# Kernel tuning notes

Measured on AMD Instinct MI355X. Metric: run time of the kernel, lower is better.

The kernel has to match this reference:

```python
import math
import jax
import jax.numpy as jnp
from jax import lax

D_MODEL = 2048
BATCH = 2
SEQ = 16384
DEPTH = 2
DEC_BATCH = 32
DEC_SEQ = 64
PAST_LEN = 4096

CHUNK = 64
N_EVEN = (DEPTH + 1) // 2
N_ODD = DEPTH // 2
D_FF = 5632
ALPHA = (2 * DEPTH) ** 0.25
BETA = (8 * DEPTH) ** -0.25
LN_EPS = 1e-5
RMS_EPS = 1e-6
POOL_WINDOWS = (2, 4, 8, 16)
POOL_GROUPS = len(POOL_WINDOWS)
POOL_CH = 384
POOL_WIDTH = POOL_GROUPS * POOL_CH
POOL_HIST = max(POOL_WINDOWS) - 1
SSM_WIDTH = D_MODEL - POOL_WIDTH
SSM_GROUP_CH = 16
SSM_GROUPS = SSM_WIDTH // SSM_GROUP_CH
SSM_STATE = 64
DT_MIN = 0.001
DT_MAX = 0.1
MLA_HEADS = 16
Q_LORA = 512
KV_LORA = 256
QK_NOPE = 64
QK_ROPE = 32
V_HEAD = 64
MLA_WIDTH = MLA_HEADS * V_HEAD
MLA_IN = Q_LORA + KV_LORA + QK_ROPE
ATTN_SCALE = (QK_NOPE + QK_ROPE) ** -0.5
ROPE_THETA = 10000.0
Q_BLOCK = 128
SG_CHUNK = 128
SG_GROUPS = 8
SG_WIDTH = D_MODEL - MLA_WIDTH
SG_CH = SG_WIDTH // SG_GROUPS
ODD_IN = MLA_IN + 2 * SG_WIDTH
NEG_INF = -1e30


def layer_norm(x, g, b):
    xf = x.astype(jnp.float32)
    mu = jnp.mean(xf, axis=-1, keepdims=True)
    var = jnp.mean(jnp.square(xf - mu), axis=-1, keepdims=True)
    return ((xf - mu) * lax.rsqrt(var + LN_EPS)).astype(x.dtype) * g + b


def rms_norm(x, g):
    xf = x.astype(jnp.float32)
    return (xf * lax.rsqrt(jnp.mean(xf * xf, axis=-1, keepdims=True) + RMS_EPS)).astype(x.dtype) * g


def swiglu_ffn(x, w1, w3, w2):
    return (jax.nn.silu(x @ w1) * (x @ w3)) @ w2


def rotary(x, pos):
    half = QK_ROPE // 2
    inv = ROPE_THETA ** (-jnp.arange(half, dtype=jnp.float32) / half)
    ang = pos.astype(jnp.float32)[:, None] * inv[None, :]
    shape = (1, x.shape[1]) + (1,) * (x.ndim - 3) + (half,)
    cos = jnp.cos(ang).reshape(shape)
    sin = jnp.sin(ang).reshape(shape)
    xf = x.astype(jnp.float32)
    x1, x2 = xf[..., :half], xf[..., half:]
    return jnp.concatenate([x1 * cos - x2 * sin, x2 * cos + x1 * sin], axis=-1).astype(x.dtype)


def pool_mixer(u, hist, pos0, w_pool, pool_scale):
    nb, s, _ = u.shape
    full = jnp.concatenate([hist, u], axis=1)
    cs = jnp.cumsum(full.astype(jnp.float32), axis=1)
    cs = jnp.concatenate([jnp.zeros((nb, 1, POOL_WIDTH), jnp.float32), cs], axis=1)
    t = jnp.arange(s)
    means = []
    for g, w in enumerate(POOL_WINDOWS):
        sl = slice(g * POOL_CH, (g + 1) * POOL_CH)
        hi = cs[:, POOL_HIST + 1:POOL_HIST + 1 + s, sl]
        lo = cs[:, POOL_HIST + 1 - w:POOL_HIST + 1 - w + s, sl]
        cnt = jnp.minimum(pos0 + t + 1, w).astype(jnp.float32)
        means.append((hi - lo) / cnt[None, :, None])
    mean = jnp.stack(means, axis=2).astype(u.dtype)
    d = mean - u.reshape(nb, s, POOL_GROUPS, POOL_CH)
    out = jnp.einsum('bsgc,gcd->bsgd', d, w_pool) * pool_scale
    return out.reshape(nb, s, POOL_WIDTH), full[:, -POOL_HIST:]


def _ssm_combine(e1, e2):
    ar, ai, br, bi = e1
    cr, ci, dr, di = e2
    return (cr * ar - ci * ai, cr * ai + ci * ar,
            cr * br - ci * bi + dr, cr * bi + ci * br + di)


def s5_mixer(u, h_re, h_im, lam_re, lam_im, log_dt, b_re, b_im, c_re, c_im, d_skip, w_glu, b_glu):
    nb, s, _ = u.shape
    f32 = jnp.float32
    uf = u.astype(f32).reshape(nb, s, SSM_GROUPS, SSM_GROUP_CH)
    dt = jnp.exp(log_dt.astype(f32))[:, None]
    lr = lam_re.astype(f32)
    li = lam_im.astype(f32)
    mag = jnp.exp(lr * dt)
    ab_re = mag * jnp.cos(li * dt)
    ab_im = mag * jnp.sin(li * dt)
    den = lr * lr + li * li
    nr = ab_re - 1.0
    co_re = (nr * lr + ab_im * li) / den
    co_im = (ab_im * lr - nr * li) / den
    br = b_re.astype(f32)
    bi = b_im.astype(f32)
    bb_re = co_re[..., None] * br - co_im[..., None] * bi
    bb_im = co_re[..., None] * bi + co_im[..., None] * br
    bu_re = jnp.einsum('bsgc,gpc->bsgp', uf, bb_re)
    bu_im = jnp.einsum('bsgc,gpc->bsgp', uf, bb_im)
    if h_re is not None:
        hr = h_re.astype(f32)
        hi = h_im.astype(f32)
        bu_re = bu_re.at[:, 0].add(ab_re * hr - ab_im * hi)
        bu_im = bu_im.at[:, 0].add(ab_re * hi + ab_im * hr)
    a_re = jnp.broadcast_to(ab_re, bu_re.shape)
    a_im = jnp.broadcast_to(ab_im, bu_im.shape)
    _, _, x_re, x_im = lax.associative_scan(_ssm_combine, (a_re, a_im, bu_re, bu_im), axis=1)
    y = (jnp.einsum('bsgp,gcp->bsgc', x_re, c_re.astype(f32))
         - jnp.einsum('bsgp,gcp->bsgc', x_im, c_im.astype(f32))
         + d_skip.astype(f32).reshape(SSM_GROUPS, SSM_GROUP_CH) * uf)
    y = y.reshape(nb, s, SSM_WIDTH).astype(u.dtype)
    g = jax.nn.gelu(y)
    out = g * jax.nn.sigmoid(g @ w_glu + b_glu)
    return out, x_re[:, -1].astype(u.dtype), x_im[:, -1].astype(u.dtype)


def mla_project(z, pos, g_q, g_kv, w_uq):
    cq = z[..., :Q_LORA]
    ckv = z[..., Q_LORA:Q_LORA + KV_LORA]
    kpe = z[..., Q_LORA + KV_LORA:MLA_IN]
    q = jnp.einsum('bsr,rhd->bshd', rms_norm(cq, g_q), w_uq)
    q_nope = q[..., :QK_NOPE]
    q_pe = rotary(q[..., QK_NOPE:], pos)
    c_kv = rms_norm(ckv, g_kv)
    k_pe = rotary(kpe, pos)
    return q_nope, q_pe, c_kv, k_pe


def mla_attend_prompt(q_nope, q_pe, c_kv, k_pe, w_uk, w_uv):
    nb, s = q_nope.shape[:2]
    k_nope = jnp.einsum('btr,rhd->bthd', c_kv, w_uk)
    v = jnp.einsum('btr,rhd->bthd', c_kv, w_uv)
    key_chunk = jnp.arange(s) // CHUNK
    nblk = s // Q_BLOCK
    qn = q_nope.reshape(nb, nblk, Q_BLOCK, MLA_HEADS, QK_NOPE).transpose(1, 0, 2, 3, 4)
    qp = q_pe.reshape(nb, nblk, Q_BLOCK, MLA_HEADS, QK_ROPE).transpose(1, 0, 2, 3, 4)

    def block(args):
        qn_b, qp_b, i = args
        sc = (jnp.einsum('bqhd,bthd->bhqt', qn_b, k_nope)
              + jnp.einsum('bqhd,btd->bhqt', qp_b, k_pe)).astype(jnp.float32) * ATTN_SCALE
        q_chunk = (i * Q_BLOCK + jnp.arange(Q_BLOCK)) // CHUNK
        mask = key_chunk[None, :] <= q_chunk[:, None]
        p = jax.nn.softmax(jnp.where(mask, sc, NEG_INF), axis=-1).astype(v.dtype)
        return jnp.einsum('bhqt,bthd->bqhd', p, v)

    out = lax.map(block, (qn, qp, jnp.arange(nblk)))
    return out.transpose(1, 0, 2, 3, 4).reshape(nb, s, MLA_WIDTH)


def mla_attend_sample(q_nope, q_pe, c_all, kpe_all, q_pos, k_pos, w_uk, w_uv):
    nb, s = q_nope.shape[:2]
    q_lat = jnp.einsum('bshd,rhd->bshr', q_nope, w_uk)
    sc = (jnp.einsum('bshr,btr->bhst', q_lat, c_all)
          + jnp.einsum('bshd,btd->bhst', q_pe, kpe_all)).astype(jnp.float32) * ATTN_SCALE
    mask = (k_pos // CHUNK)[None, :] <= (q_pos // CHUNK)[:, None]
    p = jax.nn.softmax(jnp.where(mask, sc, NEG_INF), axis=-1).astype(c_all.dtype)
    o_lat = jnp.einsum('bhst,btr->bshr', p, c_all)
    out = jnp.einsum('bshr,rhd->bshd', o_lat, w_uv)
    return out.reshape(nb, s, MLA_WIDTH)


def sgu_mixer(z, g_v, b_v, w_s, b_s):
    nb, s, _ = z.shape
    u = z[..., :SG_WIDTH]
    v = layer_norm(z[..., SG_WIDTH:], g_v, b_v)
    L = min(s, SG_CHUNK)
    vc = v.reshape(nb, s // L, L, SG_GROUPS, SG_CH)
    w = w_s[:, :L, :L] * jnp.tril(jnp.ones((L, L), w_s.dtype))
    mixed = jnp.einsum('gts,bnsgc->bntgc', w, vc) + b_s[:, :L].T[None, None, :, :, None]
    return u * mixed.reshape(nb, s, SG_WIDTH), v


def trunk(x, past_len, pool_hist, ssm_re, ssm_im, ckv_cache, kpe_cache, P):
    nb, s, _ = x.shape
    pos = past_len + jnp.arange(s, dtype=jnp.int32)
    pools, sres, sims, ckvs, kpes, sgvs = [], [], [], [], [], []
    for layer in range(DEPTH):
        ffn1 = swiglu_ffn(x, P['ffn1_w1'][layer], P['ffn1_w3'][layer], P['ffn1_w2'][layer])
        x = layer_norm(ALPHA * x + 0.5 * ffn1, P['ln_g'][layer, 0], P['ln_b'][layer, 0])
        i = layer // 2
        if layer % 2 == 0:
            z = x @ P['w_in_e'][i]
            hist = jnp.zeros((nb, POOL_HIST, POOL_WIDTH), x.dtype) if pool_hist is None else pool_hist[i]
            a_out, new_hist = pool_mixer(z[..., :POOL_WIDTH], hist, past_len, P['pool_w'][i], P['pool_scale'][i])
            h_re = None if ssm_re is None else ssm_re[i]
            h_im = None if ssm_im is None else ssm_im[i]
            b_out, s_re, s_im = s5_mixer(z[..., POOL_WIDTH:], h_re, h_im, P['ssm_lam_re'][i], P['ssm_lam_im'][i],
                                         P['ssm_log_dt'][i], P['ssm_b_re'][i], P['ssm_b_im'][i], P['ssm_c_re'][i],
                                         P['ssm_c_im'][i], P['ssm_d'][i], P['ssm_w_glu'][i], P['ssm_b_glu'][i])
            mix = jnp.concatenate([a_out, b_out], axis=-1) @ P['w_out_e'][i]
            pools.append(new_hist)
            sres.append(s_re)
# ... rest of the reference not shown
```

## Files before the change

kernel.hip:

```cpp
#include <hip/hip_runtime.h>
#include <cstdio>
#include <cstdint>

#define LAS __attribute__((address_space(3)))
#define GAS __attribute__((address_space(1)))
typedef unsigned short bf16_t;
typedef short bf16x8 __attribute__((ext_vector_type(8)));
typedef short s16x4 __attribute__((ext_vector_type(4)));
typedef float f32x4 __attribute__((ext_vector_type(4)));
typedef float f32x16 __attribute__((ext_vector_type(16)));
typedef unsigned u32x4 __attribute__((ext_vector_type(4)));
typedef unsigned u32x2 __attribute__((ext_vector_type(2)));

constexpr int DM = 2048, SEQ = 16384, MP = 2 * SEQ, MS = 32 * 64, MT = MP + MS, FF = 5632;
constexpr float ALPHA = 1.4142135623730951f;
constexpr float LN_EPS = 1e-5f, RMS_EPS = 1e-6f;
constexpr float C2 = 0.10206207261596575f * 1.4426950408889634f;
constexpr int NW = 8;

constexpr size_t O_YP = 0, O_YS = 67108864, O_POOLP = 71303168, O_SREP = 71349248, O_SIMP = 71353344, O_CKVP = 71357440, O_KPEP = 79746048,
                 O_POOLS = 80794624, O_SRES = 81531904, O_SIMS = 81597440, O_CKVS = 81662976, O_KPES = 82187264, O_SGVS = 82252800;

constexpr size_t MiB = 1u << 20;
constexpr size_t WS_CTL = 0, CTL_ZERO_BYTES = 32768;
constexpr size_t WS_ROPE = 1 * MiB, WS_KTAB = 3 * MiB, WS_A64 = 5 * MiB;
constexpr size_t WS_WUP = 8 * MiB, WS_WDN = 184 * MiB;
constexpr size_t WS_WINE = 272 * MiB, WS_WOUTE = 280 * MiB, WS_WINO = 288 * MiB, WS_WOUTO = 300 * MiB, WS_WMIXS = 308 * MiB, WS_AEXPK = 328 * MiB, WS_AEXPV = 336 * MiB,
                 WS_WQLAT = 344 * MiB, WS_WPOOL = 348 * MiB, WS_WUQ = 350 * MiB, WS_WKV = 352 * MiB, WS_WUQN = 353 * MiB, WS_WGLU = 354 * MiB, WS_WSG = 355 * MiB;
constexpr size_t WS_BT1 = 356 * MiB, WS_BT2 = 372 * MiB;
constexpr size_t WS_XB = 444 * MiB;
constexpr size_t WS_SCR = 580 * MiB;
constexpr size_t WS_H = WS_SCR;
constexpr size_t WS_ZP = 580 * MiB, WS_DP = 682 * MiB, WS_UP = 784 * MiB, WS_S1 = 838 * MiB, WS_GACT = 850 * MiB;
constexpr size_t WS_ZQ = 580 * MiB, WS_ZC = 648 * MiB, WS_ZK = 682 * MiB, WS_UB = 688 * MiB, WS_VPRE = 756 * MiB, WS_VB = 824 * MiB, WS_CQN = 892 * MiB, WS_CKVB = 926 * MiB,
                 WS_KPEB = 942 * MiB, WS_AS = 756 * MiB;
constexpr size_t WS_HISTB = 886 * MiB;
constexpr size_t WS_PART = 954 * MiB;
constexpr size_t WS_KP = 580 * MiB;
constexpr size_t WS_QP = 8 * MiB, WS_QS = 104 * MiB, WS_VP = 184 * MiB, WS_KXS = 356 * MiB;
constexpr size_t WS_END = 1024 * MiB;

constexpr int CW_TMO = 0, CW_BAR = 4096;
constexpr int LDS_BYTES = 147456, LDSCTL_OFF = 147456 - 256;

__device__ __forceinline__ unsigned f2bf(float f) { unsigned u = __builtin_bit_cast(unsigned, f); return (u + 0x7fffu + ((u >> 16) & 1u)) >> 16; }
typedef float f32x2_t __attribute__((ext_vector_type(2))); typedef __bf16 bf16x2_t __attribute__((ext_vector_type(2)));
__device__ __forceinline__ unsigned pk2(float lo, float hi) { const f32x2_t v = {lo, hi}; const bf16x2_t b = __builtin_convertvector(v, bf16x2_t); return __builtin_bit_cast(unsigned, b); }
__device__ __forceinline__ float bf2f(unsigned short u) { return __builtin_bit_cast(float, (unsigned)u << 16); }
__device__ __forceinline__ float bflo(unsigned w) { return __builtin_bit_cast(float, w << 16); }
__device__ __forceinline__ float bfhi(unsigned w) { return __builtin_bit_cast(float, w & 0xffff0000u); }
__device__ __forceinline__ void half_swap(float x, float& lo, float& hi) {
    unsigned a = __builtin_bit_cast(unsigned, x), b = a;
    asm volatile("s_nop 1\n\tv_permlane32_swap_b32 %0, %1\n\ts_nop 1" : "+v"(a), "+v"(b));
    lo = __builtin_bit_cast(float, a); hi = __builtin_bit_cast(float, b);
}
#define DPP_ADD(v, ctrl) v += __builtin_bit_cast(float, __builtin_amdgcn_update_dpp(0, __builtin_bit_cast(int, v), ctrl, 0xf, 0xf, false))
__device__ __forceinline__ float wave_sum(float v) {
    DPP_ADD(v, 0xB1); DPP_ADD(v, 0x4E); DPP_ADD(v, 0x141); DPP_ADD(v, 0x140);
    v += __builtin_bit_cast(float, __builtin_amdgcn_ds_swizzle(__builtin_bit_cast(int, v), (16 << 10) | 0x1f));
    float lo, hi; half_swap(v, lo, hi); return lo + hi;
}
__device__ __forceinline__ float ex2(float x) { return __builtin_amdgcn_exp2f(x); }
__device__ __forceinline__ float sigmoidf_(float x) { return __builtin_amdgcn_rcpf(1.f + ex2(-1.4426950408889634f * x)); }
__device__ __forceinline__ float siluf_(float x) { return x * sigmoidf_(x); }
__device__ __forceinline__ float gelu_tanh(float y) { const float z = 0.7978845608028654f * (y + 0.044715f * y * y * y); const float t = 1.f - 2.f * __builtin_amdgcn_rcpf(1.f + ex2(2.885390081777927f * z)); return 0.5f * y * (1.f + t); }
__device__ __forceinline__ u32x4 pack8(f32x4 a, f32x4 b) { u32x4 w; w.x = pk2(a[0], a[1]); w.y = pk2(a[2], a[3]); w.z = pk2(b[0], b[1]); w.w = pk2(b[2], b[3]); return w; }
__device__ __forceinline__ void dsincos(double x, double& s, double& c) {
    const double k = rint(x * 0.6366197723675814); const double y = x - k * 1.5707963267948966192;
    const double y2 = y * y;
// ... 151 lines not shown
                    for (int n = 0; n < 2; ++n) acc[a][b][m][n] = (f32x4){0.f, 0.f, 0.f, 0.f};
        cur = nxt; cA = nA; cB = nB; ++ui;
        if (wr == 1) PG8_BAR;
    }
    PG8_WAIT_V(0);
    PG8_BAR;
#undef PG8_SA
#undef PG8_SB
#undef PG8_STAGE
#undef PG8_LDA
#undef PG8_LDB
#undef PG8_MMA
#undef PG8_WAIT_V
#undef PG8_WAIT_L
#undef PG8_BAR
#undef PG8_SCHED
}

typedef const f32x4 (&AccRef)[2][2][4][2];

struct EpiSwiglu { static constexpr bool PERM = true; bf16_t* H;
    __device__ __forceinline__ void operator()(AccRef acc, const Unit& u, int wr, int wc, int fr, int fq) const {
        const int row0 = u.pm * 256 + wr * 64 + fr, col0 = u.pn * 128 + wc * 32 + 8 * fq;
#pragma unroll
        for (int ai = 0; ai < 2; ++ai)
#pragma unroll
            for (int m = 0; m < 4; ++m) { bf16_t* rowp = H + (size_t)(row0 + ai * 128 + m * 16) * FF + col0;
                f32x4 h0, h1;
#pragma unroll
                for (int e = 0; e < 4; ++e) { h0[e] = siluf_(acc[ai][0][m][0][e]) * acc[ai][1][m][0][e]; h1[e] = siluf_(acc[ai][0][m][1][e]) * acc[ai][1][m][1][e]; }
                *(u32x4*)rowp = pack8(h0, h1); }
    }
};
struct EpiResid { static constexpr bool PERM = true; const bf16_t* xsrc; bf16_t* tdst; float scale; int row_off; float* part;
    __device__ __forceinline__ void operator()(AccRef acc, const Unit& u, int wr, int wc, int fr, int fq) const {
        const int row0 = row_off + u.pm * 256 + wr * 64 + fr, col0 = u.pn * 256 + wc * 32 + 8 * fq;
        if (u.nt) {
#pragma unroll
            for (int ai = 0; ai < 2; ++ai)
#pragma unroll
                for (int m = 0; m < 4; ++m) { float* pp = part + ((size_t)u.g * MS + (row0 + ai * 128 + m * 16 - MP)) * DM + col0;
#pragma unroll
                    for (int bj = 0; bj < 2; ++bj) { *(f32x4*)(pp + bj * 128) = acc[ai][bj][m][0]; *(f32x4*)(pp + bj * 128 + 4) = acc[ai][bj][m][1]; } }
        } else {
#pragma unroll
            for (int ai = 0; ai < 2; ++ai)
#pragma unroll
                for (int m = 0; m < 4; ++m) { const size_t ro = (size_t)(row0 + ai * 128 + m * 16) * DM + col0;
#pragma unroll
                    for (int bj = 0; bj < 2; ++bj) { const u32x4 xw = *(const u32x4*)(xsrc + ro + bj * 128);
                        const f32x4 x0 = (f32x4){bflo(xw.x), bfhi(xw.x), bflo(xw.y), bfhi(xw.y)}, x1 = (f32x4){bflo(xw.z), bfhi(xw.z), bflo(xw.w), bfhi(xw.w)};
                        *(u32x4*)(tdst + ro + bj * 128) = pack8(x0 * ALPHA + acc[ai][bj][m][0] * scale, x1 * ALPHA + acc[ai][bj][m][1] * scale); } }
        }
    }
};
struct EpiZe { static constexpr bool PERM = true; bf16_t* ZP; bf16_t* UP; float* out;
    __device__ __forceinline__ void operator()(AccRef acc, const Unit& u, int wr, int wc, int fr, int fq) const {
        const int row0 = u.pm * 256 + wr * 64 + fr, col0 = u.pn * 256 + wc * 32 + 8 * fq;
#pragma unroll
        for (int ai = 0; ai < 2; ++ai)
#pragma unroll
            for (int m = 0; m < 4; ++m) { const int row = row0 + ai * 128 + m * 16;
#pragma unroll
                for (int bj = 0; bj < 2; ++bj) { const int col = col0 + bj * 128; const f32x4 v0 = acc[ai][bj][m][0], v1 = acc[ai][bj][m][1];
                    if (u.pn < 6) {
                        *(u32x4*)(ZP + (size_t)row * 1536 + col) = pack8(v0, v1);
                        float* op = nullptr;
                        if (row < MP) { const int t = row & (SEQ - 1); if (t >= SEQ - 15) op = out + O_POOLP + ((size_t)((row >> 14) * 15 + (t - (SEQ - 15))) * 1536 + col); }
                        else { const int rs = row - MP, t = rs & 63; if (t >= 49) op = out + O_POOLS + ((size_t)((rs >> 6) * 15 + (t - 49)) * 1536 + col); }
                        if (op) { *(f32x4*)op = v0; *(f32x4*)(op + 4) = v1; }
                    } else {
                        const int cs = col - 1536, g = cs >> 4, c8 = cs & 15;
                        const int chunkrow = row < MP ? (row >> 6) : 512 + ((row - MP) >> 6), i = row & 63;
                        *(u32x4*)(UP + ((size_t)g * 768 + chunkrow) * 1152 + (63 - i) * 16 + c8) = pack8(v0, v1);
                    } } }
    }
// ... 361 lines not shown
    }
    nloc = mine > 0u ? mine : 1u; nx = cnt > 0u ? cnt : 1u;
}
__device__ __forceinline__ void xcd_barrier(const XcdBarrier& b) {
    asm volatile("s_waitcnt vmcnt(0)" ::: "memory");
    __syncthreads();
    if (threadIdx.x == 0) {
        unsigned* bar = b.bar;
        __builtin_amdgcn_s_waitcnt(0);
        unsigned nloc = b.st[0], nx = b.st[1];
        if (nloc == 0u) { xcd_barrier_complete(bar, b.x, nloc, nx); b.st[0] = nloc; b.st[1] = nx; }
        const unsigned old = xb_add(&bar[XB_XSUB(b.x)], 1u);
        const unsigned gen = old / nloc;
        if (old + 1u == (gen + 1u) * nloc) {
            __builtin_amdgcn_fence(__ATOMIC_RELEASE, "agent");
            asm volatile("s_waitcnt vmcnt(0)" ::: "memory");
            const unsigned og = xb_add(&bar[XB_TOP], 1u);
            const unsigned tg = og / nx;
            if (og + 1u == (tg + 1u) * nx) xb_add(&bar[XB_TOPGEN], 1u);
            else XB_SPIN(xb_ld(&bar[XB_TOPGEN]) == tg, bar);
            __builtin_amdgcn_fence(__ATOMIC_ACQUIRE, "agent");
            xb_add(&bar[XB_XGEN(b.x)], 1u);
            asm volatile("s_waitcnt vmcnt(0)" ::: "memory");
        } else {
            XB_SPIN(xb_ld(&bar[XB_XGEN(b.x)]) == gen, bar);
            __builtin_amdgcn_fence(__ATOMIC_ACQUIRE, "agent");
            asm volatile("s_waitcnt vmcnt(0)" ::: "memory");
        }
    }
    __syncthreads();
}


__device__ __forceinline__ void ln_load(const bf16_t* T, const bf16_t* XBo, const float* PARTp, float pscale, int row, int lane, float (&v)[32]) {
    if (row >= MP) {
#pragma unroll
        for (int j = 0; j < 4; ++j) { const int c = 512 * j + 8 * lane; const u32x4 xw = *(const u32x4*)(XBo + (size_t)row * DM + c); const float* pp = PARTp + (size_t)(row - MP) * DM + c;
            const float xs[8] = {bflo(xw.x), bfhi(xw.x), bflo(xw.y), bfhi(xw.y), bflo(xw.z), bfhi(xw.z), bflo(xw.w), bfhi(xw.w)};
#pragma unroll
            for (int h = 0; h < 2; ++h) { const f32x4 ps = *(const f32x4*)(pp + 4 * h) + *(const f32x4*)(pp + 4 * h + (size_t)MS * DM) + *(const f32x4*)(pp + 4 * h + (size_t)2 * MS * DM) + *(const f32x4*)(pp + 4 * h + (size_t)3 * MS * DM);
#pragma unroll
                for (int e = 0; e < 4; ++e) v[8 * j + 4 * h + e] = xs[4 * h + e] * ALPHA + ps[e] * pscale; } }
    } else {
#pragma unroll
        for (int j = 0; j < 4; ++j) { const u32x4 tw = *(const u32x4*)(T + (size_t)row * DM + 512 * j + 8 * lane);
            v[8 * j + 0] = bflo(tw.x); v[8 * j + 1] = bfhi(tw.x); v[8 * j + 2] = bflo(tw.y); v[8 * j + 3] = bfhi(tw.y); v[8 * j + 4] = bflo(tw.z); v[8 * j + 5] = bfhi(tw.z); v[8 * j + 6] = bflo(tw.w); v[8 * j + 7] = bfhi(tw.w); }
    }
}
__device__ __forceinline__ void ln_store(bf16_t* XBo, float* Y, const float (&g)[32], const float (&bb)[32], int row, int lane, float (&v)[32], float mu, float r) {
#pragma unroll
    for (int j = 0; j < 4; ++j) { const int c = 512 * j + 8 * lane;
        const f32x4 o0 = ((f32x4){v[8 * j], v[8 * j + 1], v[8 * j + 2], v[8 * j + 3]} - mu) * r * (f32x4){g[8 * j], g[8 * j + 1], g[8 * j + 2], g[8 * j + 3]} + (f32x4){bb[8 * j], bb[8 * j + 1], bb[8 * j + 2], bb[8 * j + 3]};
        const f32x4 o1 = ((f32x4){v[8 * j + 4], v[8 * j + 5], v[8 * j + 6], v[8 * j + 7]} - mu) * r * (f32x4){g[8 * j + 4], g[8 * j + 5], g[8 * j + 6], g[8 * j + 7]} + (f32x4){bb[8 * j + 4], bb[8 * j + 5], bb[8 * j + 6], bb[8 * j + 7]};
        if (Y) { *(f32x4*)(Y + (size_t)row * DM + c) = o0; *(f32x4*)(Y + (size_t)row * DM + c + 4) = o1; }
        else *(u32x4*)(XBo + (size_t)row * DM + c) = pack8(o0, o1); }
}
__device__ __forceinline__ void ln_pass(const bf16_t* T, bf16_t* XBo, float* Y, const float* PARTp, float pscale, const float* lg, const float* lb, int gw, int NGW, int lane) {
    float g[32], bb[32];
#pragma unroll
    for (int j = 0; j < 4; ++j) { const int c = 512 * j + 8 * lane; const f32x4 g0 = *(const f32x4*)(lg + c), g1 = *(const f32x4*)(lg + c + 4), b0 = *(const f32x4*)(lb + c), b1 = *(const f32x4*)(lb + c + 4);
#pragma unroll
        for (int e = 0; e < 4; ++e) { g[8 * j + e] = g0[e]; g[8 * j + 4 + e] = g1[e]; bb[8 * j + e] = b0[e]; bb[8 * j + 4 + e] = b1[e]; } }
    const int nk = (MT - gw + NGW - 1) / NGW;
    for (int q = 0; q < nk; q += 2) {
        const int kA = q == 0 ? nk - 1 : q - 1, kB = q; const bool hasB = q + 1 < nk; const int row = gw + kA * NGW, rowB = gw + kB * NGW; const int rB = hasB ? rowB : row;
        float va[32], vb[32];
        ln_load(T, XBo, PARTp, pscale, row, lane, va); ln_load(T, XBo, PARTp, pscale, rB, lane, vb);
        float sa = 0.f, sb = 0.f;
#pragma unroll
        for (int e = 0; e < 32; ++e) { sa += va[e]; sb += vb[e]; }
        const float mua = wave_sum(sa) * (1.f / DM), mub = wave_sum(sb) * (1.f / DM); float qa = 0.f, qb = 0.f;
#pragma unroll
        for (int e = 0; e < 32; ++e) { const float da = va[e] - mua, db = vb[e] - mub; qa += da * da; qb += db * db; }
        const float ra = 1.f / sqrtf(wave_sum(qa) * (1.f / DM) + LN_EPS), rb_ = 1.f / sqrtf(wave_sum(qb) * (1.f / DM) + LN_EPS);
        ln_store(XBo, Y, g, bb, row, lane, va, mua, ra);
        if (hasB) ln_store(XBo, Y, g, bb, rowB, lane, vb, mub, rb_);
    }
}

__device__ __forceinline__ void transpose_item(const GAS float* W, int K, int N, GAS bf16_t* WT, int ldt, int coff, int map, int p0, int item, int lane) {
    const int nblk = (N + 63) >> 6, kc = item / nblk, nb = item - kc * nblk, n = nb * 64 + lane, k0 = kc * 256, k1 = (k0 + 256 < K) ? k0 + 256 : K;
    if (n < N) {
        int drow;
        if (map == 0) drow = n + p0;
        else if (map == 1) drow = (n >> 7) * 256 + (n & 127) + p0;
        else if (map == 2) drow = n < 768 ? n : (n < 800 ? 2816 + (n - 768) : n - 32);
        else { const int h = n / 96, e = n - h * 96; if (e < 64) drow = h * 64 + e; else { const int i2 = e - 64; drow = 1024 + h * 32 + 8 * ((i2 & 15) >> 2) + 4 * (i2 >> 4) + (i2 & 3); } }
        const GAS float* src = W + (size_t)k0 * N + n; GAS bf16_t* dst = WT + (size_t)drow * ldt + coff + k0;
#pragma unroll 4
        for (int k = k0; k < k1; k += 8) { float v[8];
// ... 8 lines not shown
struct SsmLam { double lr, li, dt; };
__device__ __forceinline__ SsmLam ssm_lam(const float* lam_re, const float* lam_im, const float* log_dt, int g, int p) { SsmLam s; s.lr = lam_re[g * 64 + p]; s.li = lam_im[g * 64 + p]; s.dt = dexp((double)log_dt[g]); return s; }
__device__ __forceinline__ void ssm_pow(const SsmLam& s, int k, double& wr, double& wi) { const double mag = dexp(s.lr * s.dt * k); double sn, cs; dsincos(s.li * s.dt * k, sn, cs); wr = mag * cs; wi = mag * sn; }
__device__ __forceinline__ void ssm_co(const SsmLam& s, double& cr, double& ci) { double ar, ai; ssm_pow(s, 1, ar, ai); const double den = s.lr * s.lr + s.li * s.li, nr = ar - 1.0; cr = (nr * s.lr + ai * s.li) / den; ci = (ai * s.lr - nr * s.li) / den; }

#define WUP ((bf16_t*)(ws + WS_WUP))
#define WDN ((bf16_t*)(ws + WS_WDN))
#define WINE ((bf16_t*)(ws + WS_WINE))
#define WOUTE ((bf16_t*)(ws + WS_WOUTE))
#define WINO ((bf16_t*)(ws + WS_WINO))
#define WOUTO ((bf16_t*)(ws + WS_WOUTO))
#define WMIXS ((bf16_t*)(ws + WS_WMIXS))
#define AEXPK ((bf16_t*)(ws + WS_AEXPK))
#define AEXPV ((bf16_t*)(ws + WS_AEXPV))
#define WQLAT ((bf16_t*)(ws + WS_WQLAT))
#define WPOOL ((bf16_t*)(ws + WS_WPOOL))
#define WUQ ((bf16_t*)(ws + WS_WUQ))
#define WKV ((bf16_t*)(ws + WS_WKV))
#define WUQN ((bf16_t*)(ws + WS_WUQN))
#define WGLU ((bf16_t*)(ws + WS_WGLU))
#define WSG ((bf16_t*)(ws + WS_WSG))
#define BT1 ((bf16_t*)(ws + WS_BT1))
#define BT2 ((bf16_t*)(ws + WS_BT2))
#define ROPE ((float*)(ws + WS_ROPE))
#define KTAB ((float*)(ws + WS_KTAB))
#define A64 ((float*)(ws + WS_A64))
#define XB ((bf16_t*)(ws + WS_XB))
#define HB ((bf16_t*)(ws + WS_H))
#define ZP ((bf16_t*)(ws + WS_ZP))
#define DP ((bf16_t*)(ws + WS_DP))
#define UP ((bf16_t*)(ws + WS_UP))
#define S1 ((float*)(ws + WS_S1))
#define GACT ((bf16_t*)(ws + WS_GACT))
#define HISTB ((bf16_t*)(ws + WS_HISTB))
#define ZQ ((float*)(ws + WS_ZQ))
#define ZC ((float*)(ws + WS_ZC))
#define ZK ((float*)(ws + WS_ZK))
#define UB ((bf16_t*)(ws + WS_UB))
#define VPRE ((bf16_t*)(ws + WS_VPRE))
#define VB ((bf16_t*)(ws + WS_VB))
#define CQN ((bf16_t*)(ws + WS_CQN))
#define CKVB ((bf16_t*)(ws + WS_CKVB))
#define KPEB ((bf16_t*)(ws + WS_KPEB))
#define AS ((bf16_t*)(ws + WS_AS))
#define PART ((float*)(ws + WS_PART))
#define KP ((bf16_t*)(ws + WS_KP))
#define QP ((bf16_t*)(ws + WS_QP))
#define QS ((bf16_t*)(ws + WS_QS))
#define VP ((bf16_t*)(ws + WS_VP))
#define KXS ((bf16_t*)(ws + WS_KXS))
#define TB ((bf16_t*)out)
#define MIX ((bf16_t*)((unsigned char*)out + 136 * MiB))
#define TFIN ((bf16_t*)(ws + 8 * MiB))
typedef const __attribute__((address_space(4))) Args* ArgsP;
#define PHASE_BEGIN() ArgsP ap = kap; asm volatile("" : "+s"(ap)); unsigned char* const ws = ap->ws; float* const out = ap->out; (void)ws; (void)out; \
    int tid = threadIdx.x; asm volatile("" : "+v"(tid)); int bx = blockIdx.x; asm volatile("" : "+s"(bx)); int G = gridDim.x; asm volatile("" : "+s"(G)); \
    const int lane = tid & 63, wave = __builtin_amdgcn_readfirstlane(tid >> 6), vcu = (G % 8 == 0) ? (bx % 8) * (G / 8) + bx / 8 : bx, gw = bx * NW + wave, NGW = G * NW; \
    const long gt = (long)bx * (NW * 64) + tid, NGT = (long)G * NW * 64; (void)lane; (void)wave; (void)vcu; (void)gw; (void)NGW; (void)gt; (void)NGT
__global__ void __launch_bounds__(NW * 64, 2) fwd_kernel(Args a_unused) {
    extern __shared__ __attribute__((aligned(16))) unsigned char lds_raw[];
    LAS unsigned char* lds = (LAS unsigned char*)lds_raw;
    volatile LAS unsigned* MISC = (volatile LAS unsigned*)(lds + LDSCTL_OFF);
    const ArgsP kap = (ArgsP)__builtin_amdgcn_kernarg_segment_ptr();
    unsigned* ctl = (unsigned*)(kap->ws + WS_CTL);
    if (threadIdx.x < 64) MISC[threadIdx.x] = 0u;
    __syncthreads();
    XcdBarrier bar = xcd_barrier_post(ctl + CW_BAR, MISC + 8);
#define GRID_BAR() do { XcdBarrier b_ = bar; asm volatile("" : "+s"(b_.bar), "+s"(b_.x)); xcd_barrier(b_); } while (0)

    { PHASE_BEGIN();
    {
        LAS unsigned long long* jsrc = (LAS unsigned long long*)(lds + 72 * 1024); LAS unsigned long long* jdst = jsrc + 32;
        LAS int* jK = (LAS int*)(jdst + 32); LAS int* jN = jK + 32; LAS int* jld = jN + 32; LAS int* jco = jld + 32; LAS int* jmap = jco + 32; LAS int* jp0 = jmap + 32; LAS int* jst = jp0 + 32;
        if (tid == 0) {
            int nj = 0, st = 0;
#define ADDJOB(src_, K_, N_, dst_, ld_, co_, map_, p0_) do { jsrc[nj] = (unsigned long long)(uintptr_t)(src_); jdst[nj] = (unsigned long long)(uintptr_t)(dst_); jK[nj] = (K_); jN[nj] = (N_); jld[nj] = (ld_); jco[nj] = (co_); \
                jmap[nj] = (map_); jp0[nj] = (p0_); jst[nj] = st; st += (((K_) + 255) / 256) * (((N_) + 63) / 64); ++nj; } while (0)
            for (int l = 0; l < 1; ++l) for (int f = 0; f < 1; ++f) { const int idx = l * 2 + f;
// ... 45 lines not shown
        for (long i = gt; i < 32 * 64 * 64; i += NGT) { const int p = (int)(i & 63), j = (int)((i >> 6) & 63), g = (int)(i >> 12);
            const SsmLam L = ssm_lam(ap->in[18], ap->in[19], ap->in[20], g, p); double wr_, wi_; ssm_pow(L, j + 1, wr_, wi_);
#pragma unroll
            for (int c = 0; c < 16; ++c) { const double cr = ap->in[23][(size_t)(g * 16 + c) * 64 + p], ci = ap->in[24][(size_t)(g * 16 + c) * 64 + p];
                bf16_t* d = BT2 + ((size_t)g * 1024 + j * 16 + c) * 1152 + 1024 + p; d[0] = (bf16_t)f2bf((float)(cr * wr_ - ci * wi_)); d[64] = (bf16_t)f2bf((float)(-(cr * wi_ + ci * wr_))); } }
        for (long i = gt; i < 32 * 64; i += NGT) { const SsmLam L = ssm_lam(ap->in[18], ap->in[19], ap->in[20], (int)(i >> 6), (int)(i & 63)); double wr_, wi_; ssm_pow(L, 64, wr_, wi_); A64[i * 2] = (float)wr_; A64[i * 2 + 1] = (float)wi_; }
        for (int item = bx; item < 256; item += G) {
            const int g = item >> 3, kq = item & 7;
            LAS float* sB = (LAS float*)(lds + 80 * 1024);
            LAS float* sC = sB + 2048;
            LAS float* sW = sC + 2048;
            for (int e = tid; e < 1024; e += NW * 64) { const int p = e >> 4, c = e & 15; const SsmLam L = ssm_lam(ap->in[18], ap->in[19], ap->in[20], g, p); double cr, ci; ssm_co(L, cr, ci);
                const double br = ap->in[21][(size_t)(g * 64 + p) * 16 + c], bi = ap->in[22][(size_t)(g * 64 + p) * 16 + c]; sB[e * 2] = (float)(cr * br - ci * bi); sB[e * 2 + 1] = (float)(cr * bi + ci * br);
                const int c2 = e >> 6, p2 = e & 63; sC[e * 2] = ap->in[23][(size_t)(g * 16 + c2) * 64 + p2]; sC[e * 2 + 1] = ap->in[24][(size_t)(g * 16 + c2) * 64 + p2]; }
            for (int kk = 0; kk < 8; ++kk) { const int k = kq * 8 + kk;
                __syncthreads();
                if (tid < 64) { const SsmLam L = ssm_lam(ap->in[18], ap->in[19], ap->in[20], g, tid); double wr_, wi_; ssm_pow(L, k, wr_, wi_); sW[tid * 2] = (float)wr_; sW[tid * 2 + 1] = (float)wi_; }
                __syncthreads();
                if (tid < 256) { const int c = tid >> 4, cp = tid & 15; float acc = 0.f;
                    for (int p = 0; p < 64; ++p) { const float cr = sC[(c * 64 + p) * 2], ci = sC[(c * 64 + p) * 2 + 1], wr_ = sW[p * 2], wi_ = sW[p * 2 + 1], br = sB[(p * 16 + cp) * 2], bi = sB[(p * 16 + cp) * 2 + 1];
                        const float tr = cr * wr_ - ci * wi_, ti = cr * wi_ + ci * wr_; acc += tr * br - ti * bi; }
                    if (k == 0 && c == cp) acc += ap->in[25][g * 16 + c];
                    KTAB[((size_t)g * 64 + k) * 256 + tid] = acc; } }
            __syncthreads();
        }
    }
    } GRID_BAR();

#pragma clang loop unroll(disable)
    for (int sl = 0; sl < 4; ++sl) {
        const int layer = sl >> 1, f = sl & 1;
        if (sl == 1) {
            { PHASE_BEGIN();
            for (long i = gt; i < 32L * 15 * 1536 / 8; i += NGT) { const float* src = ap->in[2] + i * 8; *(u32x4*)(HISTB + i * 8) = pack8(*(const f32x4*)src, *(const f32x4*)(src + 4)); }
            { pg8::Gemm g{XB, WINE, DM, DM, DM}; pg8::TileOrder S; S.init(MT / 256, 8, G, bx); pg8::EpiZe E{ZP, UP, out}; pg8::gemm_phase(lds, g, S, E); }
            if (bx >= 64 && bx < 96) { pg8::Gemm g{AEXPK, WUQN, 1024, 1024, 1024}; pg8::TileOrder S; S.init(16, 2, 32, bx - 64); pg8::EpiPlain E{WQLAT, 512}; pg8::gemm_phase(lds, g, S, E); }
            if (bx >= 96) { pg8::Gemm g{WOUTO, AEXPV, 1024, DM, 1024}; pg8::TileOrder S; S.init(8, 16, 160, bx - 96); pg8::EpiPlain E{WMIXS, 5120}; pg8::gemm_phase(lds, g, S, E); }
            } GRID_BAR(); { PHASE_BEGIN();
            { pg8::Gemm g{UP, BT1, 1024, 1152, 1024}; pg8::GroupOrder S; S.init(32, 3, 1, 3, 1, G, bx); pg8::EpiS1 E{S1}; pg8::gemm_phase(lds, g, S, E); }
            for (int it = NGW - 1 - gw; it < 2176 * 3; it += NGW) {
                const int rb = it / 3, cg = it % 3, col = cg * 512 + lane * 8, pg = col / 384, w = 2 << pg, wmax = 4 << cg;
                const int row0 = rb * 16; const bool smp = row0 >= MP; const int t0 = smp ? ((row0 - MP) & 63) : (row0 & (SEQ - 1)); const int rowb = row0 - t0;
                const bf16_t* zb = ZP + (size_t)rowb * 1536 + col; bf16_t* dp = DP + ((size_t)pg * MT + row0) * 384 + (col - pg * 384);
                const float icw = 1.f / (float)w;
                float sm[8];
#pragma unroll
                for (int e = 0; e < 8; ++e) sm[e] = 0.f;
#define UNPK(W_, F_) do { F_[0] = bflo(W_.x); F_[1] = bfhi(W_.x); F_[2] = bflo(W_.y); F_[3] = bfhi(W_.y); F_[4] = bflo(W_.z); F_[5] = bfhi(W_.z); F_[6] = bflo(W_.w); F_[7] = bfhi(W_.w); } while (0)
                const bf16_t* hb = HISTB + (size_t)(smp ? ((row0 - MP) >> 6) : 0) * 15 * 1536 + col; const bool early = !smp && t0 < 15;
#define ZSRC(tt_) ((tt_) >= 0 ? zb + (size_t)(tt_) * 1536 : hb + (size_t)(15 + (tt_)) * 1536)
                { u32x4 pz[15];
#pragma unroll
                    for (int k = 1; k < 16; ++k) { const int tt = t0 - (k < wmax ? k : 1); pz[k - 1] = *(const u32x4*)ZSRC(tt); }
#pragma unroll
                    for (int k = 1; k < 16; ++k) { float f[8]; UNPK(pz[k - 1], f); const float mk = (k < w && (smp || t0 - k >= 0)) ? 1.f : 0.f;
#pragma unroll
                        for (int e = 0; e < 8; ++e) sm[e] += mk * f[e]; }
#pragma unroll
                    for (int r8 = 0; r8 < 16; r8 += 8) { u32x4 za[8], ya[8];
#pragma unroll
                        for (int i = 0; i < 8; ++i) { const int t = t0 + r8 + i, ty = t - w + 1; za[i] = *(const u32x4*)(zb + (size_t)t * 1536); ya[i] = *(const u32x4*)ZSRC(ty); }
#pragma unroll
                        for (int i = 0; i < 8; ++i) { float f[8], y[8]; UNPK(za[i], f); UNPK(ya[i], y); const int t = t0 + r8 + i;
                            const float ic = (early && t + 1 < w) ? __builtin_amdgcn_rcpf((float)(t + 1)) : icw, my = (smp || t - w + 1 >= 0) ? 1.f : 0.f;
#pragma unroll
                            for (int e = 0; e < 8; ++e) sm[e] += f[e];
                            *(u32x4*)(dp + (size_t)(r8 + i) * 384) = pack8((f32x4){sm[0] * ic - f[0], sm[1] * ic - f[1], sm[2] * ic - f[2], sm[3] * ic - f[3]}, (f32x4){sm[4] * ic - f[4], sm[5] * ic - f[5], sm[6] * ic - f[6], sm[7] * ic - f[7]});
#pragma unroll
                            for (int e = 0; e < 8; ++e) sm[e] -= my * y[e]; } }
                }
#undef ZSRC
#undef UNPK
            }
            } GRID_BAR(); { PHASE_BEGIN();
            if (wave == 0 && bx >= G - 64) {
                const int cb_ = bx - (G - 64), b = cb_ >> 5, g = cb_ & 31, p = lane; const float ar = A64[(g * 64 + p) * 2], ai = A64[(g * 64 + p) * 2 + 1];
                float hr = 0.f, hi_ = 0.f;
                for (int kb = 0; kb < 256; kb += 16) { float sr[16], si[16];
#pragma unroll
                    for (int j = 0; j < 16; ++j) { const size_t row = (size_t)g * 768 + b * 256 + kb + j; sr[j] = S1[row * 128 + p]; si[j] = S1[row * 128 + 64 + p]; }
#pragma unroll
                    for (int j = 0; j < 16; ++j) { const size_t row = (size_t)g * 768 + b * 256 + kb + j;
                        UP[row * 1152 + 1024 + p] = (bf16_t)f2bf(hr); UP[row * 1152 + 1088 + p] = (bf16_t)f2bf(hi_);
                        const float nr = ar * hr - ai * hi_ + sr[j], ni = ar * hi_ + ai * hr + si[j]; hr = nr; hi_ = ni; } }
                out[O_SREP + (size_t)(b * 32 + g) * 64 + p] = hr; out[O_SIMP + (size_t)(b * 32 + g) * 64 + p] = hi_;
            } else if (bx >= 64 && bx < G - 64) {
                const int it = (bx - 64) * NW + wave;
                if (it < 1024) { const int b = it >> 5, g = it & 31, p = lane; const float ar = A64[(g * 64 + p) * 2], ai = A64[(g * 64 + p) * 2 + 1];
                    const float hr = ap->in[3][(size_t)(b * 32 + g) * 64 + p], hi_ = ap->in[4][(size_t)(b * 32 + g) * 64 + p]; const size_t row = (size_t)g * 768 + 512 + b;
                    UP[row * 1152 + 1024 + p] = (bf16_t)f2bf(hr); UP[row * 1152 + 1088 + p] = (bf16_t)f2bf(hi_);
                    const float sr = S1[row * 128 + p], si = S1[row * 128 + 64 + p];
                    out[O_SRES + (size_t)(b * 32 + g) * 64 + p] = ar * hr - ai * hi_ + sr; out[O_SIMS + (size_t)(b * 32 + g) * 64 + p] = ar * hi_ + ai * hr + si; }
            }
            { pg8::Gemm g{DP, WPOOL, 384, 384, 384}; pg8::GroupOrder S;
              if (G != 256) S.init(4, MT / 256, 2, MT / 256, 2, G, bx);
              else if (bx < 192) { S.init(4, MT / 256, 2, MT / 256, 2, 192, bx); S.total = 960; }
              else S.init(4, MT / 256, 2, MT / 256, 2, 64, 960 + bx - 192);
              pg8::EpiPool E{MIX, ap->in[17]}; pg8::gemm_phase(lds, g, S, E); }
            } GRID_BAR(); { PHASE_BEGIN();
            { pg8::Gemm g{UP, BT2, 1152, 1152, 1152}; pg8::EpiS2 E{GACT};
              if (G == 256) { pg8::S5Order S; S.init(bx); pg8::gemm_phase(lds, g, S, E); }
              else { pg8::GroupOrder S; S.init(32, 3, 4, 3, 4, G, bx); pg8::gemm_phase(lds, g, S, E); } }
            } GRID_BAR(); { PHASE_BEGIN();
            { pg8::Gemm g{GACT, WGLU, 512, 512, 512}; pg8::TileOrder S; S.init(MT / 256, 2, G, bx); pg8::EpiGlu E{GACT, ap->in[27], MIX}; pg8::gemm_phase(lds, g, S, E); }
// ... 175 lines not shown
```

Measured before the change: 12.17 ms.

## Store split-K partials in bf16 and read pooling history directly from fp32 cache

The split-K residual partial sums for the sample rows are now written and read as bf16 instead of fp32, halving that scratch traffic in the GEMM epilogue and the LayerNorm load. The pre-pass that converted the fp32 pooling history cache into a bf16 scratch buffer is removed. Pooling rows now take a fast path with no masking when t0>=15 and a slow path that reads the fp32 history directly otherwise. The cost is lower precision in the partial sums, which are rounded to bf16 before being summed, and a divergent branch in the pooling loop.

```diff
diff --git a/kernel.hip b/kernel.hip
--- a/kernel.hip
+++ b/kernel.hip
@@ -34,7 +34,6 @@
 constexpr size_t WS_ZP = 580 * MiB, WS_DP = 682 * MiB, WS_UP = 784 * MiB, WS_S1 = 838 * MiB, WS_GACT = 850 * MiB;
 constexpr size_t WS_ZQ = 580 * MiB, WS_ZC = 648 * MiB, WS_ZK = 682 * MiB, WS_UB = 688 * MiB, WS_VPRE = 756 * MiB, WS_VB = 824 * MiB, WS_CQN = 892 * MiB, WS_CKVB = 926 * MiB,
                  WS_KPEB = 942 * MiB, WS_AS = 756 * MiB;
-constexpr size_t WS_HISTB = 886 * MiB;
 constexpr size_t WS_PART = 954 * MiB;
 constexpr size_t WS_KP = 580 * MiB;
 constexpr size_t WS_QP = 8 * MiB, WS_QS = 104 * MiB, WS_VP = 184 * MiB, WS_KXS = 356 * MiB;
@@ -252,16 +251,16 @@
                 *(u32x4*)rowp = pack8(h0, h1); }
     }
 };
-struct EpiResid { static constexpr bool PERM = true; const bf16_t* xsrc; bf16_t* tdst; float scale; int row_off; float* part;
+struct EpiResid { static constexpr bool PERM = true; const bf16_t* xsrc; bf16_t* tdst; float scale; int row_off; bf16_t* part;
     __device__ __forceinline__ void operator()(AccRef acc, const Unit& u, int wr, int wc, int fr, int fq) const {
         const int row0 = row_off + u.pm * 256 + wr * 64 + fr, col0 = u.pn * 256 + wc * 32 + 8 * fq;
         if (u.nt) {
 #pragma unroll
             for (int ai = 0; ai < 2; ++ai)
 #pragma unroll
-                for (int m = 0; m < 4; ++m) { float* pp = part + ((size_t)u.g * MS + (row0 + ai * 128 + m * 16 - MP)) * DM + col0;
-#pragma unroll
-                    for (int bj = 0; bj < 2; ++bj) { *(f32x4*)(pp + bj * 128) = acc[ai][bj][m][0]; *(f32x4*)(pp + bj * 128 + 4) = acc[ai][bj][m][1]; } }
+                for (int m = 0; m < 4; ++m) { bf16_t* pp = part + ((size_t)u.g * MS + (row0 + ai * 128 + m * 16 - MP)) * DM + col0;
+#pragma unroll
+                    for (int bj = 0; bj < 2; ++bj) *(u32x4*)(pp + bj * 128) = pack8(acc[ai][bj][m][0], acc[ai][bj][m][1]); }
         } else {
 #pragma unroll
             for (int ai = 0; ai < 2; ++ai)
@@ -689,15 +688,15 @@
 }
 
 
-__device__ __forceinline__ void ln_load(const bf16_t* T, const bf16_t* XBo, const float* PARTp, float pscale, int row, int lane, float (&v)[32]) {
+__device__ __forceinline__ void ln_load(const bf16_t* T, const bf16_t* XBo, const bf16_t* PARTp, float pscale, int row, int lane, float (&v)[32]) {
     if (row >= MP) {
 #pragma unroll
-        for (int j = 0; j < 4; ++j) { const int c = 512 * j + 8 * lane; const u32x4 xw = *(const u32x4*)(XBo + (size_t)row * DM + c); const float* pp = PARTp + (size_t)(row - MP) * DM + c;
-            const float xs[8] = {bflo(xw.x), bfhi(xw.x), bflo(xw.y), bfhi(xw.y), bflo(xw.z), bfhi(xw.z), bflo(xw.w), bfhi(xw.w)};
-#pragma unroll
-            for (int h = 0; h < 2; ++h) { const f32x4 ps = *(const f32x4*)(pp + 4 * h) + *(const f32x4*)(pp + 4 * h + (size_t)MS * DM) + *(const f32x4*)(pp + 4 * h + (size_t)2 * MS * DM) + *(const f32x4*)(pp + 4 * h + (size_t)3 * MS * DM);
-#pragma unroll
-                for (int e = 0; e < 4; ++e) v[8 * j + 4 * h + e] = xs[4 * h + e] * ALPHA + ps[e] * pscale; } }
+        for (int j = 0; j < 4; ++j) { const int c = 512 * j + 8 * lane; const u32x4 xw = *(const u32x4*)(XBo + (size_t)row * DM + c); const bf16_t* pp = PARTp + (size_t)(row - MP) * DM + c;
+            const u32x4 s0 = *(const u32x4*)pp, s1 = *(const u32x4*)(pp + (size_t)MS * DM), s2 = *(const u32x4*)(pp + (size_t)2 * MS * DM), s3 = *(const u32x4*)(pp + (size_t)3 * MS * DM);
+            const unsigned xv[4] = {xw.x, xw.y, xw.z, xw.w}, a0[4] = {s0.x, s0.y, s0.z, s0.w}, a1[4] = {s1.x, s1.y, s1.z, s1.w}, a2[4] = {s2.x, s2.y, s2.z, s2.w}, a3[4] = {s3.x, s3.y, s3.z, s3.w};
+#pragma unroll
+            for (int e = 0; e < 4; ++e) { v[8 * j + 2 * e] = bflo(xv[e]) * ALPHA + ((bflo(a0[e]) + bflo(a1[e])) + (bflo(a2[e]) + bflo(a3[e]))) * pscale;
+                v[8 * j + 2 * e + 1] = bfhi(xv[e]) * ALPHA + ((bfhi(a0[e]) + bfhi(a1[e])) + (bfhi(a2[e]) + bfhi(a3[e]))) * pscale; } }
     } else {
 #pragma unroll
         for (int j = 0; j < 4; ++j) { const u32x4 tw = *(const u32x4*)(T + (size_t)row * DM + 512 * j + 8 * lane);
@@ -712,7 +711,7 @@
         if (Y) { *(f32x4*)(Y + (size_t)row * DM + c) = o0; *(f32x4*)(Y + (size_t)row * DM + c + 4) = o1; }
         else *(u32x4*)(XBo + (size_t)row * DM + c) = pack8(o0, o1); }
 }
-__device__ __forceinline__ void ln_pass(const bf16_t* T, bf16_t* XBo, float* Y, const float* PARTp, float pscale, const float* lg, const float* lb, int gw, int NGW, int lane) {
+__device__ __forceinline__ void ln_pass(const bf16_t* T, bf16_t* XBo, float* Y, const bf16_t* PARTp, float pscale, const float* lg, const float* lb, int gw, int NGW, int lane) {
     float g[32], bb[32];
 #pragma unroll
     for (int j = 0; j < 4; ++j) { const int c = 512 * j + 8 * lane; const f32x4 g0 = *(const f32x4*)(lg + c), g1 = *(const f32x4*)(lg + c + 4), b0 = *(const f32x4*)(lb + c), b1 = *(const f32x4*)(lb + c + 4);
@@ -787,7 +786,6 @@
 #define UP ((bf16_t*)(ws + WS_UP))
 #define S1 ((float*)(ws + WS_S1))
 #define GACT ((bf16_t*)(ws + WS_GACT))
-#define HISTB ((bf16_t*)(ws + WS_HISTB))
 #define ZQ ((float*)(ws + WS_ZQ))
 #define ZC ((float*)(ws + WS_ZC))
 #define ZK ((float*)(ws + WS_ZK))
@@ -798,7 +796,7 @@
 #define CKVB ((bf16_t*)(ws + WS_CKVB))
 #define KPEB ((bf16_t*)(ws + WS_KPEB))
 #define AS ((bf16_t*)(ws + WS_AS))
-#define PART ((float*)(ws + WS_PART))
+#define PART ((bf16_t*)(ws + WS_PART))
 #define KP ((bf16_t*)(ws + WS_KP))
 #define QP ((bf16_t*)(ws + WS_QP))
 #define QS ((bf16_t*)(ws + WS_QS))
@@ -910,7 +908,6 @@
         const int layer = sl >> 1, f = sl & 1;
         if (sl == 1) {
             { PHASE_BEGIN();
-            for (long i = gt; i < 32L * 15 * 1536 / 8; i += NGT) { const float* src = ap->in[2] + i * 8; *(u32x4*)(HISTB + i * 8) = pack8(*(const f32x4*)src, *(const f32x4*)(src + 4)); }
             { pg8::Gemm g{XB, WINE, DM, DM, DM}; pg8::TileOrder S; S.init(MT / 256, 8, G, bx); pg8::EpiZe E{ZP, UP, out}; pg8::gemm_phase(lds, g, S, E); }
             if (bx >= 64 && bx < 96) { pg8::Gemm g{AEXPK, WUQN, 1024, 1024, 1024}; pg8::TileOrder S; S.init(16, 2, 32, bx - 64); pg8::EpiPlain E{WQLAT, 512}; pg8::gemm_phase(lds, g, S, E); }
             if (bx >= 96) { pg8::Gemm g{WOUTO, AEXPV, 1024, DM, 1024}; pg8::TileOrder S; S.init(8, 16, 160, bx - 96); pg8::EpiPlain E{WMIXS, 5120}; pg8::gemm_phase(lds, g, S, E); }
@@ -925,29 +922,43 @@
 #pragma unroll
                 for (int e = 0; e < 8; ++e) sm[e] = 0.f;
 #define UNPK(W_, F_) do { F_[0] = bflo(W_.x); F_[1] = bfhi(W_.x); F_[2] = bflo(W_.y); F_[3] = bfhi(W_.y); F_[4] = bflo(W_.z); F_[5] = bfhi(W_.z); F_[6] = bflo(W_.w); F_[7] = bfhi(W_.w); } while (0)
-                const bf16_t* hb = HISTB + (size_t)(smp ? ((row0 - MP) >> 6) : 0) * 15 * 1536 + col; const bool early = !smp && t0 < 15;
-#define ZSRC(tt_) ((tt_) >= 0 ? zb + (size_t)(tt_) * 1536 : hb + (size_t)(15 + (tt_)) * 1536)
-                { u32x4 pz[15];
-#pragma unroll
-                    for (int k = 1; k < 16; ++k) { const int tt = t0 - (k < wmax ? k : 1); pz[k - 1] = *(const u32x4*)ZSRC(tt); }
-#pragma unroll
-                    for (int k = 1; k < 16; ++k) { float f[8]; UNPK(pz[k - 1], f); const float mk = (k < w && (smp || t0 - k >= 0)) ? 1.f : 0.f;
+                if (t0 >= 15) {
+                    u32x4 pz[15];
+#pragma unroll
+                    for (int k = 1; k < 16; ++k) pz[k - 1] = *(const u32x4*)(zb + (size_t)(t0 - (k < wmax ? k : 1)) * 1536);
+#pragma unroll
+                    for (int k = 1; k < 16; ++k) { float f[8]; UNPK(pz[k - 1], f); const float mk = k < w ? 1.f : 0.f;
 #pragma unroll
                         for (int e = 0; e < 8; ++e) sm[e] += mk * f[e]; }
 #pragma unroll
                     for (int r8 = 0; r8 < 16; r8 += 8) { u32x4 za[8], ya[8];
 #pragma unroll
-                        for (int i = 0; i < 8; ++i) { const int t = t0 + r8 + i, ty = t - w + 1; za[i] = *(const u32x4*)(zb + (size_t)t * 1536); ya[i] = *(const u32x4*)ZSRC(ty); }
-#pragma unroll
-                        for (int i = 0; i < 8; ++i) { float f[8], y[8]; UNPK(za[i], f); UNPK(ya[i], y); const int t = t0 + r8 + i;
-                            const float ic = (early && t + 1 < w) ? __builtin_amdgcn_rcpf((float)(t + 1)) : icw, my = (smp || t - w + 1 >= 0) ? 1.f : 0.f;
+                        for (int i = 0; i < 8; ++i) { za[i] = *(const u32x4*)(zb + (size_t)(t0 + r8 + i) * 1536); ya[i] = *(const u32x4*)(zb + (size_t)(t0 + r8 + i - w + 1) * 1536); }
+#pragma unroll
+                        for (int i = 0; i < 8; ++i) { float f[8], y[8]; UNPK(za[i], f); UNPK(ya[i], y);
 #pragma unroll
                             for (int e = 0; e < 8; ++e) sm[e] += f[e];
-                            *(u32x4*)(dp + (size_t)(r8 + i) * 384) = pack8((f32x4){sm[0] * ic - f[0], sm[1] * ic - f[1], sm[2] * ic - f[2], sm[3] * ic - f[3]}, (f32x4){sm[4] * ic - f[4], sm[5] * ic - f[5], sm[6] * ic - f[6], sm[7] * ic - f[7]});
-#pragma unroll
-                            for (int e = 0; e < 8; ++e) sm[e] -= my * y[e]; } }
+                            *(u32x4*)(dp + (size_t)(r8 + i) * 384) = pack8((f32x4){sm[0] * icw - f[0], sm[1] * icw - f[1], sm[2] * icw - f[2], sm[3] * icw - f[3]}, (f32x4){sm[4] * icw - f[4], sm[5] * icw - f[5], sm[6] * icw - f[6], sm[7] * icw - f[7]});
+#pragma unroll
+                            for (int e = 0; e < 8; ++e) sm[e] -= y[e]; } }
+                } else {
+                    const float* hist = ap->in[2] + (size_t)(smp ? ((row0 - MP) >> 6) : 0) * 15 * 1536 + col;
+#define ZF8(tt, F_) do { const int tt_ = (tt); if (tt_ >= 0) { const u32x4 z_ = *(const u32x4*)(zb + (size_t)tt_ * 1536); UNPK(z_, F_); } \
+                        else if (smp) { const f32x4 h0_ = *(const f32x4*)(hist + (size_t)(15 + tt_) * 1536), h1_ = *(const f32x4*)(hist + (size_t)(15 + tt_) * 1536 + 4); \
+                            F_[0] = h0_[0]; F_[1] = h0_[1]; F_[2] = h0_[2]; F_[3] = h0_[3]; F_[4] = h1_[0]; F_[5] = h1_[1]; F_[6] = h1_[2]; F_[7] = h1_[3]; } \
+                        else { _Pragma("unroll") for (int e_ = 0; e_ < 8; ++e_) F_[e_] = 0.f; } } while (0)
+                    for (int k = 1; k < w; ++k) { float f[8]; ZF8(t0 - k, f);
+#pragma unroll
+                        for (int e = 0; e < 8; ++e) sm[e] += f[e]; }
+                    for (int i = 0; i < 16; ++i) { const int t = t0 + i; float f[8], y[8]; ZF8(t, f); ZF8(t - w + 1, y);
+                        const float ic = (smp || t + 1 >= w) ? icw : 1.f / (float)(t + 1);
+#pragma unroll
+                        for (int e = 0; e < 8; ++e) sm[e] += f[e];
+                        *(u32x4*)(dp + (size_t)i * 384) = pack8((f32x4){sm[0] * ic - f[0], sm[1] * ic - f[1], sm[2] * ic - f[2], sm[3] * ic - f[3]}, (f32x4){sm[4] * ic - f[4], sm[5] * ic - f[5], sm[6] * ic - f[6], sm[7] * ic - f[7]});
+#pragma unroll
+                        for (int e = 0; e < 8; ++e) sm[e] -= y[e]; }
+#undef ZF8
                 }
-#undef ZSRC
 #undef UNPK
             }
             } GRID_BAR(); { PHASE_BEGIN();
```

After: 12.13 ms. Within noise of the previous version (-0.4%).
